# Kernel tuning notes

Hardware: AMD Instinct MI355X
Metric: run time of the kernel (lower is better)

Reference implementation:

```python
import math
import jax, jax.numpy as jnp
from jax import lax
import numpy as np

D_MODEL = 1024
BATCH = 2
SEQ = 8192
DEPTH = 2
DEC_BATCH = 32
DEC_SEQ = 4
PAST_LEN = 16384

N_MIXERS = 4
MIX_W = D_MODEL // N_MIXERS
N_HEADS_MIX = 4
HEAD_DIM = MIX_W // N_HEADS_MIX
DILATIONS = ((128, 1), (512, 4), (2048, 16))
MAX_WINDOW = max(w for w, _ in DILATIONS)
ATTN_BLOCK = 128
N_BUCKETS = 32
MAX_DISTANCE = MAX_WINDOW
MLSTM_CHUNK = 128
HGRN_CHUNK = 16
MLP_CHUNK = 128
D_FF = 4 * D_MODEL
EPS = 1e-6
NEG = -1e30
LB_FLOOR = 1e-30

SPLIT_SIZES = (MIX_W, MIX_W, MIX_W,
               MIX_W, MIX_W, MIX_W, MIX_W, N_HEADS_MIX, N_HEADS_MIX,
               MIX_W, MIX_W,
               MIX_W, MIX_W, MIX_W, MIX_W)
D_IN = sum(SPLIT_SIZES)
SPLIT_POINTS = tuple(int(c) for c in np.cumsum(SPLIT_SIZES)[:-1])


def rmsnorm(x, g):
    xf = x.astype(jnp.float32)
    y = xf * lax.rsqrt(jnp.mean(xf * xf, axis=-1, keepdims=True) + EPS)
    return (y * g.astype(jnp.float32)).astype(x.dtype)


def headnorm(h, g):
    return rmsnorm(h, g.reshape(N_HEADS_MIX, HEAD_DIM))


def rel_bucket(dist):
    max_exact = N_BUCKETS // 2
    d = jnp.maximum(dist, 1).astype(jnp.float32)
    large = max_exact + (jnp.log(d / max_exact) / math.log(MAX_DISTANCE / max_exact)
                         * (N_BUCKETS - max_exact)).astype(jnp.int32)
    large = jnp.clip(large, max_exact, N_BUCKETS - 1)
    return jnp.where(dist < max_exact, dist, large)


def _to_chunks(a, L):
    B, T, H = a.shape[:3]
    a = a.astype(jnp.float32).reshape((B, T // L, L, H) + a.shape[3:])
    return jnp.moveaxis(a, (1, 3), (0, 2))


def _from_chunks(a):
    nc, B, H, L = a.shape[:4]
    a = jnp.moveaxis(a, (0, 2), (1, 3))
    return a.reshape((B, nc * L, H) + a.shape[4:])


def dilated_window_attention(q, k, v, k_past, v_past, rel_bias):
    B, T, H, dh = q.shape
    P = k_past.shape[1]
    pad = MAX_WINDOW - P
    f32 = jnp.float32
    zeros = jnp.zeros((B, pad, H, dh), f32)
    kp = jnp.concatenate([zeros, k_past.astype(f32), k.astype(f32)], axis=1)
    vp = jnp.concatenate([zeros, v_past.astype(f32), v.astype(f32)], axis=1)
    qf = q.astype(f32) * (HEAD_DIM ** -0.5)
    qb = ATTN_BLOCK if T % ATTN_BLOCK == 0 else T
    nb = T // qb
    patterns = []
    for w, d in DILATIONS:
        offs = jnp.arange(w // d + 1, dtype=jnp.int32) * d
        bias = rel_bias[rel_bucket(offs)].T.astype(f32)
        patterns.append((offs, bias))

    def block(s):
        qblk = lax.dynamic_slice_in_dim(qf, s, qb, axis=1)
        qpos = MAX_WINDOW + s + jnp.arange(qb, dtype=jnp.int32)
        lses, outs = [], []
        for offs, bias in patterns:
            idx = qpos[:, None] - offs[None, :]
            kg = jnp.take(kp, idx, axis=1, mode='clip')
            vg = jnp.take(vp, idx, axis=1, mode='clip')
            logits = jnp.einsum('bqhd,bqjhd->bhqj', qblk, kg) + bias[None, :, None, :]
            logits = jnp.where((idx >= pad)[None, None], logits, NEG)
            m = jnp.max(logits, axis=-1, keepdims=True)
            p = jnp.exp(logits - m)
            den = jnp.sum(p, axis=-1)
            o = jnp.einsum('bhqj,bqjhd->bqhd', p, vg) / jnp.transpose(den, (0, 2, 1))[..., None]
            lses.append(jnp.transpose(m[..., 0] + jnp.log(den), (0, 2, 1)))
            outs.append(o)
        wts = jax.nn.softmax(jnp.stack(lses, 0), axis=0)
        return jnp.einsum('pbqh,pbqhd->bqhd', wts, jnp.stack(outs, 0))

    out = lax.map(block, jnp.arange(nb, dtype=jnp.int32) * qb)
    return jnp.moveaxis(out, 0, 1).reshape(B, T, H, dh)


def mlstm_chunkwise(q, k, v, i_pre, log_f, C0, n0, m0):
    B, T, H, dh = q.shape
    L = MLSTM_CHUNK if T % MLSTM_CHUNK == 0 else T
    qc, kc, vc = _to_chunks(q, L), _to_chunks(k, L) * (dh ** -0.5), _to_chunks(v, L)
    ic, fc = _to_chunks(i_pre, L), _to_chunks(log_f, L)
    causal = jnp.tril(jnp.ones((L, L), bool))

    def step(carry, xs):
        C, n, m = carry
        qt, kt, vt, it, ft = xs
        b = jnp.cumsum(ft, axis=-1)
        D = jnp.where(causal, b[..., :, None] - b[..., None, :] + it[..., None, :], NEG)
        g = b + m[..., None]
        m_t = jnp.maximum(g, jnp.max(D, axis=-1))
        Dexp = jnp.exp(D - m_t[..., None])
        gexp = jnp.exp(g - m_t)
        S = jnp.einsum('bhtd,bhsd->bhts', qt, kt) * Dexp
        num = jnp.einsum('bhts,bhsd->bhtd', S, vt) + gexp[..., None] * jnp.einsum('bhvk,bhtk->bhtv', C, qt)
        nq = jnp.sum(S, axis=-1) + gexp * jnp.einsum('bhk,bhtk->bht', n, qt)
        h = num / jnp.maximum(jnp.abs(nq), jnp.exp(-m_t))[..., None]
        m_new = m_t[..., -1]
        wk = jnp.exp(b[..., -1:] - b + it - m_new[..., None])
        dc = jnp.exp(b[..., -1] + m - m_new)
        C_new = dc[..., None, None] * C + jnp.einsum('bhs,bhsv,bhsk->bhvk', wk, vt, kt)
        n_new = dc[..., None] * n + jnp.einsum('bhs,bhsk->bhk', wk, kt)
        return (C_new, n_new, m_new), h

    f32 = jnp.float32
    (C, n, m), h = lax.scan(step, (C0.astype(f32), n0.astype(f32), m0.astype(f32)), (qc, kc, vc, ic, fc))
    return _from_chunks(h), C, n, m


def hgrn2_chunkwise(q, log_f, k, v, S0):
    B, T, H, dk = q.shape
    L = HGRN_CHUNK if T % HGRN_CHUNK == 0 else T
    qc, fc, kc, vc = _to_chunks(q, L), _to_chunks(log_f, L), _to_chunks(k, L), _to_chunks(v, L)
    causal = jnp.tril(jnp.ones((L, L), bool))

    def step(S, xs):
        qt, ft, kt, vt = xs
        b = jnp.cumsum(ft, axis=2)
        diff = jnp.where(causal[..., None], b[:, :, :, None, :] - b[:, :, None, :, :], NEG)
        A = jnp.einsum('bhtd,bhsd,bhtsd->bhts', qt, kt, jnp.exp(diff))
        o = jnp.einsum('bhts,bhsv->bhtv', A, vt) + jnp.einsum('bhtd,bhdv->bhtv', qt * jnp.exp(b), S)
        bL = b[:, :, -1:, :]
        S_new = jnp.exp(bL[:, :, 0, :])[..., None] * S + jnp.einsum('bhsd,bhsv->bhdv', kt * jnp.exp(bL - b), vt)
        return S_new, o

    S, o = lax.scan(step, S0.astype(jnp.float32), (qc, fc, kc, vc))
    return _from_chunks(o), S


def chunk_spatial_gate(u, v, w_s, b_s):
    B, T, H, c = v.shape
    nc = -(-T // MLP_CHUNK)
    Tp = nc * MLP_CHUNK
    vp = jnp.pad(v, ((0, 0), (0, Tp - T), (0, 0), (0, 0))).reshape(B, nc, MLP_CHUNK, H, c)
    w = jnp.where(jnp.tril(jnp.ones((MLP_CHUNK, MLP_CHUNK), bool)), w_s, 0)
    s = jnp.einsum('hts,bnshc->bnthc', w, vp) + b_s.T[None, None, :, :, None]
    return u * s.reshape(B, Tp, H, c)[:, :T]


def layer(x, k_past, v_past, C0, n0, m0, S0, keep,
          w_in, w_out, g_attn, g_mlp, w_up, w_down, b_i, b_f, g_mlstm, g_cv, w_s, b_s, lb, g_hgrn, rel_bias):
    B, T, _ = x.shape
    H, dh = N_HEADS_MIX, HEAD_DIM
    f32 = jnp.float32
    z = rmsnorm(x, g_attn) @ w_in
    aq, ak, av, bq, bk, bv, bo, bi, bf, cu, cv, dq, df, di, dg = jnp.split(z, SPLIT_POINTS, axis=-1)
    heads = lambda a: a.reshape(B, T, H, dh)
    ka, va = heads(ak), heads(av)
    out_a = dilated_window_attention(heads(aq), ka, va, k_past, v_past, rel_bias).reshape(B, T, MIX_W)
    k_keep = jnp.concatenate([k_past.astype(ka.dtype), ka], axis=1)[:, -keep:]
    v_keep = jnp.concatenate([v_past.astype(va.dtype), va], axis=1)[:, -keep:]
    i_pre = bi.astype(f32) + b_i.astype(f32)
    log_fb = jax.nn.log_sigmoid(bf.astype(f32) + b_f.astype(f32))
    hb, C1, n1, m1 = mlstm_chunkwise(heads(bq), heads(bk), heads(bv), i_pre, log_fb, C0, n0, m0)
    out_b = jax.nn.sigmoid(bo.astype(f32)) * headnorm(hb, g_mlstm).reshape(B, T, MIX_W)
    v_rows = heads(rmsnorm(jax.nn.gelu(cv), g_cv))
    out_c = chunk_spatial_gate(heads(jax.nn.gelu(cu)), v_rows, w_s, b_s).reshape(B, T, MIX_W)
    lbf = lb.astype(f32)
    dff = df.astype(f32)
    log_fd = jnp.logaddexp(jnp.log(jnp.maximum(lbf, LB_FLOOR)), jnp.log1p(-lbf) + jax.nn.log_sigmoid(dff))
    kd = (1.0 - lbf) * jax.nn.sigmoid(-dff)
    hd, S1 = hgrn2_chunkwise(heads(dq), heads(log_fd), heads(kd), heads(di), S0)
    out_d = headnorm(hd, g_hgrn).reshape(B, T, MIX_W) * jax.nn.silu(dg.astype(f32))
    mix = jnp.concatenate([out_a.astype(x.dtype), out_b.astype(x.dtype),
                           out_c.astype(x.dtype), out_d.astype(x.dtype)], axis=-1)
    x = x + mix @ w_out
    hm = rmsnorm(x, g_mlp) @ w_up
    x = x + jnp.square(jax.nn.relu(hm)) @ w_down
    return x, k_keep, v_keep, C1, n1, m1, S1, v_rows


def setup_inputs(seed: int = 0) -> dict:
    key = jax.random.key(seed)
    ks = jax.random.split(key, 24)
    H, dh = N_HEADS_MIX, HEAD_DIM
    wb = min(MAX_WINDOW, PAST_LEN)
    nrm = lambda k, shape, s: jax.random.normal(k, shape, jnp.float32) * s
    b_f = jnp.broadcast_to(jnp.linspace(3.0, 6.0, H, dtype=jnp.float32), (DEPTH, H)) + nrm(ks[14], (DEPTH, H), 0.1)
    return {
        'x_prompt': nrm(ks[0], (BATCH, SEQ, D_MODEL), 1.0),
        'x_sample': nrm(ks[1], (DEC_BATCH, DEC_SEQ, D_MODEL), 1.0),
        'cache_k_win': nrm(ks[2], (DEPTH, DEC_BATCH, wb, H, dh), 1.0),
        'cache_v_win': nrm(ks[3], (DEPTH, DEC_BATCH, wb, H, dh), 1.0),
        'state_mlstm_C': nrm(ks[4], (DEPTH, DEC_BATCH, H, dh, dh), 0.1),
        'state_mlstm_n': nrm(ks[5], (DEPTH, DEC_BATCH, H, dh), 0.1),
        'state_mlstm_m': nrm(ks[6], (DEPTH, DEC_BATCH, H), 1.0),
        'state_hgrn_S': nrm(ks[7], (DEPTH, DEC_BATCH, H, dh, dh), 0.5),
        'rel_bias': nrm(ks[8], (N_BUCKETS, H), 0.5),
        'w_in': nrm(ks[9], (DEPTH, D_MODEL, D_IN), D_MODEL ** -0.5),
        'w_out': nrm(ks[10], (DEPTH, D_MODEL, D_MODEL), D_MODEL ** -0.5),
        'g_attn': 1.0 + nrm(ks[11], (DEPTH, D_MODEL), 0.01),
        'g_mlp': 1.0 + nrm(ks[12], (DEPTH, D_MODEL), 0.01),
        'w_up': nrm(ks[13], (DEPTH, D_MODEL, D_FF), D_MODEL ** -0.5),
        'w_down': nrm(ks[15], (DEPTH, D_FF, D_MODEL), D_FF ** -0.5),
        'b_i': nrm(ks[16], (DEPTH, H), 0.1),
        'b_f': b_f,
        'g_mlstm': 1.0 + nrm(ks[17], (DEPTH, MIX_W), 0.01),
        'g_cv': 1.0 + nrm(ks[18], (DEPTH, MIX_W), 0.01),
        'w_s': nrm(ks[19], (DEPTH, H, MLP_CHUNK, MLP_CHUNK), MLP_CHUNK ** -0.5),
        'b_s': 1.0 + nrm(ks[20], (DEPTH, H, MLP_CHUNK), 0.01),
        'hgrn_lb': nrm(ks[21], (DEPTH, MIX_W), 0.5),
        'g_hgrn': 1.0 + nrm(ks[22], (DEPTH, MIX_W), 0.01),
        'g_final': 1.0 + nrm(ks[23], (D_MODEL,), 0.01),
    }


def reference(x_prompt, x_sample, cache_k_win, cache_v_win, state_mlstm_C, state_mlstm_n, state_mlstm_m,
              state_hgrn_S, rel_bias, w_in, w_out, g_attn, g_mlp, w_up, w_down, b_i, b_f, g_mlstm, g_cv,
              w_s, b_s, hgrn_lb, g_hgrn, g_final):
    f32 = jnp.float32
# ... rest of the reference not shown
```

## Files before the change

kernel.hip:

```cpp
#include <hip/hip_runtime.h>
#include <hip/hip_cooperative_groups.h>
#include <cstdio>
#include <cstdint>
namespace cg = cooperative_groups;

namespace pg8 {
#define PG8_LAS __attribute__((address_space(3)))
typedef unsigned short bf16_t;
typedef short bf16x8 __attribute__((ext_vector_type(8)));
typedef float f32x4 __attribute__((ext_vector_type(4)));
typedef unsigned u32x4 __attribute__((ext_vector_type(4)));
constexpr int BM = 256, BK = 64, HALF = 128, HTB = HALF * BK * 2  , STAGE_BYTES = 8 * HTB, NXCD = 8, WGM = 8;

__host__ __device__ __forceinline__ int lds_byte(int r, int c) { const int st = (r >> 4) * 2 + (c >> 5), rr = r & 15, cc = c & 31, ob = rr * 64 + cc * 2; return st * 1024 + (ob ^ (((ob >> 9) & 1) << 5)); }
__host__ __device__ __forceinline__ void stage_rc(int b, int& R, int& C) { const int st = b / 1024, sb = b % 1024, swz = sb ^ (((sb >> 9) & 1) << 5); R = (st >> 1) * 16 + swz / 64; C = (st & 1) * 32 + (swz % 64) / 2; }
__host__ __device__ __forceinline__ int perm32(int rho) { const int n = rho >> 4, i = rho & 15; return 8 * (i >> 2) + 4 * n + (i & 3); }

struct Unit { int pm, pn; };
struct Gemm { const bf16_t* A; const bf16_t* Bt; int M, N, K; };

struct StaticOrder {
    int nM, nN, nwg, G, c;
    __host__ __device__ void init(int M, int N, int G_, int c_) { nM = M / BM; nN = N / BM; nwg = nM * nN; G = G_; c = c_; }
    __host__ __device__ bool next(int i, Unit& u) const {
// ... 227 lines not shown
    return v;
}
DEVI float sum16(float v) {
    v = sum8(v);
    v += __builtin_bit_cast(float, __builtin_amdgcn_update_dpp(0, __builtin_bit_cast(int, v), 0x140, 0xF, 0xF, true));
    return v;
}
DEVI float frcp(float x) { return __builtin_amdgcn_rcpf(x); }
DEVI float sigmoidf_(float x) { return frcp(1.0f + __expf(-x)); }
DEVI float log1pexp_neg(float a) { return __logf(1.0f + __expf(-a)); }
DEVI float log_sigmoid(float x) { return fminf(x, 0.f) - log1pexp_neg(fabsf(x)); }
DEVI float gelu_tanh(float x) { const float u = 0.7978845608028654f * (x + 0.044715f * x * x * x); return x * frcp(1.0f + __expf(-2.0f * u)); }

#define GAS __attribute__((address_space(1)))
struct InPtrs { GAS const float* const __attribute__((address_space(4)))* p; DEVI const float* operator[](int i) const { return (const float*)p[i]; } };
struct ParamsDev { GAS const float* in[N_IN]; GAS float* out; GAS unsigned char* ws; int ph_lo, ph_hi; };
struct Ctx {
    InPtrs in; float* out; unsigned char* ws;
    LAS unsigned char* lds; int tid, lane, wave, G, bid;
    DEVI bf16_t* Z() const { return (bf16_t*)(ws + WS_Z); }
    DEVI bf16_t* MIX() const { return (bf16_t*)(ws + WS_MIX); }
    DEVI bf16_t* Hb() const { return (bf16_t*)(ws + WS_H); }
    DEVI bf16_t* X1() const { return (bf16_t*)(ws + WS_X1); }
    DEVI bf16_t* X2() const { return (bf16_t*)(ws + WS_X2); }
    DEVI float* SSQ() const { return (float*)(ws + WS_SMALL + SM_SSQ); }
    DEVI float* BT() const { return (float*)(ws + WS_SMALL + SM_BT); }
};

DEVI Ctx relaunder(const Ctx& c0) {
    Ctx c = c0; int t = c0.wave * 64 + lane_opaque(); asm volatile("" : "+v"(t)); c.tid = t; c.lane = t & 63; c.wave = c0.wave;
    auto inp = c0.in.p; asm volatile("" : "+s"(inp)); c.in.p = inp; GAS unsigned char* w = (GAS unsigned char*)c0.ws; asm volatile("" : "+s"(w)); c.ws = (unsigned char*)w; GAS float* o = (GAS float*)c0.out; asm volatile("" : "+s"(o)); c.out = (float*)o; return c;
}
constexpr int CW_QUEUE = 4096;
struct WorkQueue {
    unsigned* ctr; int nxt;
    DEVI void prefetch(const Ctx& c) { int t = 0; if (c.wave == 0 && lane_opaque() == 0) t = (int)__hip_atomic_fetch_add(ctr, 1u, __ATOMIC_RELAXED, __HIP_MEMORY_SCOPE_AGENT); nxt = t; }
    DEVI void start(const Ctx& c, unsigned* counter) { ctr = counter; nxt = 0; prefetch(c); }
    DEVI int pop(const Ctx& c) {
        LAS int* slot = (LAS int*)(c.lds + LDS_BYTES - 32);
        __syncthreads();
        if (c.wave == 0 && lane_opaque() == 0) *slot = nxt;
        __syncthreads();
        return *slot;
    }
};

DEVI float row_rs(const float* ssq, int row) {
    const f32x4* p = (const f32x4*)(ssq + (size_t)row * 16); const f32x4 a = p[0], b = p[1], c2 = p[2], d = p[3];
    const float s = ((a[0] + a[1]) + (a[2] + a[3])) + ((b[0] + b[1]) + (b[2] + b[3])) + ((c2[0] + c2[1]) + (c2[2] + c2[3])) + ((d[0] + d[1]) + (d[2] + d[3]));
    return rsqrtf(s * (1.0f / DM) + EPSN);
}
template <int ACT  > struct EpiRowScaleBf16 {
    static constexpr bool PERM = true, WIDE = true, AFTER_DRAIN = false;
    bf16_t* O; int ldc; const float* ssq; LAS unsigned char* stg;
    __device__ __forceinline__ void operator()(const pg8::f32x4 (&acc)[2][2][4][2], const pg8::Unit& u, int wr, int wc, int fr, int fq) const {
        const int row0 = u.pm * 256 + wr * 64 + fr;
        const int lane = fr + 16 * fq, rr = lane >> 3, sg = lane & 7;
        LAS unsigned char* my = stg + (wr * 4 + wc) * 2048;
        float rsv[2];
#pragma unroll
        for (int j = 0; j < 2; ++j) { const int row = row0 + (fq >> 1) * 128 + (2 * (fq & 1) + j) * 16; rsv[j] = row_rs(ssq, row < NTOK ? row : NTOK - 1); }
        bf16_t* obase = O + (size_t)(u.pm * 256 + wr * 64 + rr) * ldc + u.pn * 256 + wc * 64 + sg * 8;
#pragma unroll
        for (int ai = 0; ai < 2; ++ai)
#pragma unroll
            for (int m = 0; m < 4; ++m) {
// ... 580 lines not shown
        float mxs = fmaxf(u0, u1);
#pragma unroll
        for (int o = 1; o < 64; o <<= 1) { const float y = shfl_up_f(mxs, o); if (lane >= o) mxs = fmaxf(mxs, y); }
        float ex = shfl_up_f(mxs, 1); if (lane == 0) ex = NEGV;
        const float c0 = fmaxf(ex, u0), c1 = fmaxf(c0, u1);
        F[2 * lane] = b0; F[2 * lane + 1] = b1; F[128 + 2 * lane] = u0; F[128 + 2 * lane + 1] = u1; F[256 + 2 * lane] = fmaxf(b0 + mprev, b0 + c0); F[256 + 2 * lane + 1] = fmaxf(b1 + mprev, b1 + c1);
        if (lane == 63) { F[704] = b1; F[705] = mxs; }
    }
    __syncthreads();
}
constexpr int ML_V = 0, ML_K = RSTG, ML_F = 2 * RSTG, ML_P = ML_F + 4096;
DEVI void mlstm_chunk_state(const Ctx& c, int layer, int hh, size_t row0, float* Uout, float* nout, float* mout, float* bout) {
    LAS unsigned char* VS = c.lds + ML_V; LAS unsigned char* KS = c.lds + ML_K; LAS float* F = (LAS float*)(c.lds + ML_F); LAS float* NP_ = (LAS float*)(c.lds + ML_P);
    const bf16_t* Z = c.Z(); const int tid = c.tid, lane = c.lane, i = lane & 15, gq = lane >> 4;
    const StageRegs vreg = stage_load(Z + row0 * NZ + ZC_BV + hh * 64, tid), kreg = stage_load(Z + row0 * NZ + ZC_BK + hh * 64, tid);
    GateRegs gr{}; if (c.wave == 0) gr = gate_load(c, layer, row0, hh);
    __syncthreads();
    stage_store(VS, vreg, tid);
    mlstm_scalars(c, F, gr, 0.f);
    const float bL = F[704], umax = F[705];
    { const int tt = tid >> 2, ch = tid & 3; const float wsc = 0.125f * __expf(F[128 + tt] - umax);
#pragma unroll
      for (int e = 0; e < 2; ++e) { float f[8]; unpack8(kreg.v[e], f);
#pragma unroll
          for (int j = 0; j < 8; ++j) f[j] *= wsc;
          union { u32x4 u; bf16x8_t v; } pk; pk.v = pack8(f); *(LAS u32x4*)(KS + tt * 144 + (2 * ch + e) * 16) = pk.u; } }
    __syncthreads();
    { const int mt = c.wave >> 1, nt0 = 2 * (c.wave & 1);
      f32x4 acc0 = (f32x4){0.f, 0.f, 0.f, 0.f}, acc1 = acc0;
#pragma unroll
      for (int ks = 0; ks < 4; ++ks) { const bf16x8_t vf = lds_tfrag(VS, ks, 16 * mt + i, gq), k0 = lds_tfrag(KS, ks, 16 * nt0 + i, gq), k1 = lds_tfrag(KS, ks, 16 * (nt0 + 1) + i, gq);
          acc0 = __builtin_amdgcn_mfma_f32_16x16x32_bf16(vf, k0, acc0, 0, 0, 0); acc1 = __builtin_amdgcn_mfma_f32_16x16x32_bf16(vf, k1, acc1, 0, 0, 0); }
#pragma unroll
      for (int r = 0; r < 4; ++r) { Uout[(16 * mt + 4 * gq + r) * 64 + 16 * nt0 + i] = acc0[r]; Uout[(16 * mt + 4 * gq + r) * 64 + 16 * (nt0 + 1) + i] = acc1[r]; } }
    { const int k = tid & 63, part = tid >> 6; float sum = 0.f;
#pragma unroll
      for (int s = 0; s < 16; ++s) sum += bf2f(*(const LAS unsigned short*)(KS + (16 * part + s) * 144 + k * 2));
      NP_[part * 64 + k] = sum; }
    __syncthreads();
    if (tid < 64) { float sum = 0.f;
#pragma unroll
        for (int p8 = 0; p8 < 8; ++p8) sum += NP_[p8 * 64 + tid];
        nout[tid] = sum; }
    if (tid == 0) { mout[0] = bL + umax; bout[0] = bL; }
}
DEVI void mlstm_chunk_out(const Ctx& c, int layer, int hh, size_t row0, const float* Cp, const float* np, const float* mp_) {
    LAS unsigned char* VS = c.lds + ML_V; LAS float* F = (LAS float*)(c.lds + ML_F);
    const bf16_t* Z = c.Z(); const int tid = c.tid, lane = c.lane, i = lane & 15, gq = lane >> 4, w = c.wave;
    const int t = 16 * w + i;
    const StageRegs vreg = stage_load(Z + row0 * NZ + ZC_BV + hh * 64, tid);
    GateRegs gr{}; if (w == 0) gr = gate_load(c, layer, row0, hh);
    const float npv = (tid >= 128 && tid < 192) ? np[tid - 128] : 0.f;
    const float mprev = mp_[0];
    bf16x8_t qf[2], kfr[8][2];
    { const bf16_t* qp = Z + (row0 + t) * NZ + ZC_BQ + hh * 64 + 8 * gq; qf[0] = *(const bf16x8_t*)qp; qf[1] = *(const bf16x8_t*)(qp + 32); }
#pragma unroll
    for (int kt = 0; kt < 8; ++kt) if (kt <= w) { const bf16_t* kp = Z + (row0 + 16 * kt + i) * NZ + ZC_BK + hh * 64 + 8 * gq; kfr[kt][0] = *(const bf16x8_t*)kp; kfr[kt][1] = *(const bf16x8_t*)(kp + 32); }
    __syncthreads();
    stage_store(VS, vreg, tid);
    if (tid >= 128 && tid < 192) F[640 + tid - 128] = npv;
    mlstm_scalars(c, F, gr, mprev);
    u32x2 bog[4]; f32x4 gmv[4];
#pragma unroll
    for (int dt = 0; dt < 4; ++dt) { const int col = hh * 64 + 16 * dt + 4 * gq; gmv[dt] = *(const f32x4*)(c.in[I_GML] + layer * 256 + col); bog[dt] = *(const u32x2*)(Z + (row0 + t) * NZ + ZC_BO + col); }
    const float bt = F[t], mt_ = F[256 + t], wt = bt - mt_, gI = __expf(bt + mprev - mt_);
    f32x4 s[8]; float nqi = 0.f;
#pragma unroll
    for (int kt = 0; kt < 8; ++kt) {
        s[kt] = (f32x4){0.f, 0.f, 0.f, 0.f};
        if (kt <= w) {
            f32x4 a = (f32x4){0.f, 0.f, 0.f, 0.f};
            a = __builtin_amdgcn_mfma_f32_16x16x32_bf16(kfr[kt][0], qf[0], a, 0, 0, 0);
            a = __builtin_amdgcn_mfma_f32_16x16x32_bf16(kfr[kt][1], qf[1], a, 0, 0, 0);
            const f32x4 uu = *(const LAS f32x4*)(F + 128 + 16 * kt + 4 * gq);
#pragma unroll
            for (int r = 0; r < 4; ++r) { const bool valid = (16 * kt + 4 * gq + r) <= t; const float val = a[r] * 0.125f * __expf(valid ? uu[r] + wt : NEGV); a[r] = val; nqi += val; }
            s[kt] = a;
// ... 57 lines not shown
    SEG[seg * 64 + d] = run;
    __syncthreads();
    float off = 0.f;
    for (int s2 = 0; s2 < seg; ++s2) off += SEG[s2 * 64 + d];
#pragma unroll 4
    for (int tt = 0; tt < 16; ++tt) BC[(16 * seg + tt) * 64 + d] += off;
    __syncthreads();
}
DEVI void hgrn_chunk_state(const Ctx& c, int layer, int hh, size_t row0, float* Uout  , float* dec_out) {
    LAS unsigned char* VS = c.lds + HG_V; LAS unsigned char* KS = c.lds + HG_K; LAS float* BC = (LAS float*)(c.lds + HG_BC);
    const bf16_t* Z = c.Z(); const int tid = c.tid, lane = c.lane, i = lane & 15, gq = lane >> 4;
    const StageRegs vreg = stage_load(Z + row0 * NZ + ZC_DI + hh * 64, tid), freg = stage_load(Z + row0 * NZ + ZC_DF + hh * 64, tid);
    const DecayRegs dr = decay_load(c, layer, hh, row0);
    float lb16[2][8];
#pragma unroll
    for (int e = 0; e < 2; ++e) hgrn_lb8(c, layer, hh * 64 + 8 * (2 * (tid & 3) + e), lb16[e]);
    __syncthreads();
    stage_store(VS, vreg, tid);
    hgrn_cumdecay(c, dr);
    { const int tt = tid >> 2, ch = tid & 3;
#pragma unroll
      for (int e = 0; e < 2; ++e) { const int d0 = 8 * (2 * ch + e); float f[8]; unpack8(freg.v[e], f);
#pragma unroll
          for (int j = 0; j < 8; ++j) { const float lbv = lb16[e][j]; float lfd, kd; hgrn_logf_kd(lbv, __logf(fmaxf(lbv, 1e-30f)), __logf(1.0f - lbv), f[j], lfd, kd);
              f[j] = kd * __expf(BC[127 * 64 + d0 + j] - BC[tt * 64 + d0 + j]); }
          union { u32x4 u; bf16x8_t v; } pk; pk.v = pack8(f); *(LAS u32x4*)(KS + tt * 144 + (2 * ch + e) * 16) = pk.u; } }
    __syncthreads();
    { const int mt = c.wave >> 1, nt0 = 2 * (c.wave & 1);
      f32x4 acc0 = (f32x4){0.f, 0.f, 0.f, 0.f}, acc1 = acc0;
#pragma unroll
      for (int ks = 0; ks < 4; ++ks) { const bf16x8_t vf = lds_tfrag(VS, ks, 16 * mt + i, gq), k0 = lds_tfrag(KS, ks, 16 * nt0 + i, gq), k1 = lds_tfrag(KS, ks, 16 * (nt0 + 1) + i, gq);
          acc0 = __builtin_amdgcn_mfma_f32_16x16x32_bf16(vf, k0, acc0, 0, 0, 0); acc1 = __builtin_amdgcn_mfma_f32_16x16x32_bf16(vf, k1, acc1, 0, 0, 0); }
#pragma unroll
      for (int r = 0; r < 4; ++r) { Uout[(16 * mt + 4 * gq + r) * 64 + 16 * nt0 + i] = acc0[r]; Uout[(16 * mt + 4 * gq + r) * 64 + 16 * (nt0 + 1) + i] = acc1[r]; } }
    if (tid < 64) dec_out[tid] = __expf(BC[127 * 64 + tid]);
}
DEVI void hgrn_chunk_out(const Ctx& c, int layer, int hh, size_t row0, const float* Sst  ) {
    LAS unsigned char* VS = c.lds + HG_V; LAS float* BC = (LAS float*)(c.lds + HG_BC);
    const bf16_t* Z = c.Z(); const int tid = c.tid, lane = c.lane, i = lane & 15, gq = lane >> 4, w = c.wave;
    const int t = 16 * w + i;
    const StageRegs vreg = stage_load(Z + row0 * NZ + ZC_DI + hh * 64, tid);
    const DecayRegs dr = decay_load(c, layer, hh, row0);
    u32x4 qraw[2], dfr[8][2]; f32x4 spr[4][2][2]; u32x2 dgg[4]; f32x4 gmv[4];
#pragma unroll
    for (int ks = 0; ks < 2; ++ks) qraw[ks] = *(const u32x4*)(Z + (row0 + t) * NZ + ZC_DQ + hh * 64 + 32 * ks + 8 * gq);
#pragma unroll
    for (int kt = 0; kt < 8; ++kt) if (kt <= w) {
#pragma unroll
        for (int ks = 0; ks < 2; ++ks) dfr[kt][ks] = *(const u32x4*)(Z + (row0 + 16 * kt + i) * NZ + ZC_DF + hh * 64 + 32 * ks + 8 * gq); }
    float oml[2][8]; bf16x8_t qf1[2], qf2[2];
#pragma unroll
    for (int ks = 0; ks < 2; ++ks) { hgrn_lb8(c, layer, hh * 64 + 32 * ks + 8 * gq, oml[ks]);
#pragma unroll
        for (int j = 0; j < 8; ++j) oml[ks][j] = 1.0f - oml[ks][j]; }
    __syncthreads();
    stage_store(VS, vreg, tid);
    hgrn_cumdecay(c, dr);
#pragma unroll
    for (int ks = 0; ks < 2; ++ks) { float qv[8]; unpack8(qraw[ks], qv); float q1[8], q2[8];
        const f32x4 b0 = *(const LAS f32x4*)(BC + t * 64 + 32 * ks + 8 * gq), b1 = *(const LAS f32x4*)(BC + t * 64 + 32 * ks + 8 * gq + 4);
        f32x4 r0 = (f32x4){0.f, 0.f, 0.f, 0.f}, r1 = r0;
        if (w > 0) { r0 = *(const LAS f32x4*)(BC + (16 * w - 1) * 64 + 32 * ks + 8 * gq); r1 = *(const LAS f32x4*)(BC + (16 * w - 1) * 64 + 32 * ks + 8 * gq + 4); }
#pragma unroll
        for (int j = 0; j < 8; ++j) { const float bj = j < 4 ? b0[j] : b1[j - 4], rj = j < 4 ? r0[j] : r1[j - 4];
            q1[j] = qv[j] * oml[ks][j] * __expf(bj - rj); q2[j] = qv[j] * __expf(bj); }
        qf1[ks] = pack8(q1); qf2[ks] = pack8(q2); }
    f32x4 s[8];
#pragma unroll
// ... 107 lines not shown
    if (it < 2 * PER_T_P) {
        const int kv = it / PER_T_P, r = it % PER_T_P; float* o = c.out + (kv ? O_VWP : O_KWP) + (size_t)layer * 2 * WB * 256 + (size_t)r * 16384; const int zc = kv ? ZC_AV : ZC_AK;
        for (int i = c.tid; i < 4096; i += NTHREADS) { const size_t e = (size_t)r * 16384 + 4 * i; const int b = (int)(e / (WB * 256)), rr = (int)((e / 256) % WB), col = (int)(e % 256);
            const u32x2 u = *(const u32x2*)(Z + ((size_t)b * TSEQ + (TSEQ - WB) + rr) * NZ + zc + col); *(f32x4*)(o + 4 * i) = (f32x4){bflo(u.x), bfhi(u.x), bflo(u.y), bfhi(u.y)}; }
    } else {
        it -= 2 * PER_T_P; const int kv = it / PER_T_S, r = it % PER_T_S; float* o = c.out + (kv ? O_VWS : O_KWS) + (size_t)layer * DECB * WB * 256 + (size_t)r * 16384; const int zc = kv ? ZC_AV : ZC_AK;
        const float* src = c.in[kv ? I_CV : I_CK] + (size_t)layer * DECB * WB * 256;
        if ((r & 31) != 31) {
            const f32x4* s4 = (const f32x4*)(src + (size_t)r * 16384 + DECT * 256); f32x4* o4 = (f32x4*)o; f32x4 v[8];
#pragma unroll
            for (int k = 0; k < 8; ++k) v[k] = __builtin_nontemporal_load(s4 + c.tid + k * NTHREADS);
#pragma unroll
            for (int k = 0; k < 8; ++k) __builtin_nontemporal_store(v[k], o4 + c.tid + k * NTHREADS);
            return;
        }
        for (int i = c.tid; i < 4096; i += NTHREADS) { const size_t e = (size_t)r * 16384 + 4 * i; const int b = (int)(e / (WB * 256)), rr = (int)((e / 256) % WB), col = (int)(e % 256);
            f32x4 val;
            if (rr < WB - DECT) val = *(const f32x4*)(src + ((size_t)b * WB + rr + DECT) * 256 + col);
            else { const u32x2 u = *(const u32x2*)(Z + ((size_t)NPR + b * DECT + (rr - (WB - DECT))) * NZ + zc + col); val = (f32x4){bflo(u.x), bfhi(u.x), bflo(u.y), bfhi(u.y)}; }
            *(f32x4*)(o + 4 * i) = val; }
    }
}
constexpr int N_BIG = 2 * DECB * 8;
DEVI void big_copy_item(const Ctx& c, int layer, int it) {
    const int kv = it >> 8, b = (it >> 3) & 31, j = it & 7, n16 = (j == 7) ? 3 : 4;
    const size_t off = ((size_t)(layer * DECB + b) * WB) * 256 + (size_t)j * 4 * 16384;
    const f32x4* s4 = (const f32x4*)(c.in[kv ? I_CV : I_CK] + off + DECT * 256); f32x4* o4 = (f32x4*)(c.out + (kv ? O_VWS : O_KWS) + off);
    f32x4 v[32];
#pragma unroll
    for (int k = 0; k < 32; ++k) if (k < 8 * n16) v[k] = __builtin_nontemporal_load(s4 + c.tid + k * NTHREADS);
#pragma unroll
    for (int k = 0; k < 32; ++k) if (k < 8 * n16) __builtin_nontemporal_store(v[k], o4 + c.tid + k * NTHREADS);
}
DEVI void phase_mix_local(const Ctx& c0, int layer0, int qslot) {
    WorkQueue q; q.start(c0, (unsigned*)(c0.ws + WS_CTL) + CW_QUEUE + 64 * (2 * layer0) + 64 * 8 * qslot);
    for (;;) {
        const int pos = q.pop(c0);
        if (pos >= 2208) break;
        int it; bool big = false;
        if (pos < 64) it = 1440 + pos;
        else if (pos >= 64 + 102 * 21) { big = true; it = 510 + (pos - (64 + 102 * 21)); }
        else { const int p = pos - 64, g = p / 21, m = p % 21;
            if ((m & 3) == 3) { big = true; it = g * 5 + (m >> 2); }
            else { const int nb = g * 16 + m - ((m + 1) >> 2);
                if (nb < 416) it = nb;
                else { const int p2 = nb - 416, g2 = p2 / 19, m2 = p2 % 19; it = (m2 < 16) ? 416 + g2 * 16 + m2 : 1504 + g2 * 3 + (m2 - 16); } } }
        const Ctx c = relaunder(c0); int layer = layer0; asm volatile("" : "+s"(layer));
        float* MU = (float*)(c.ws + WS_MU); float* HU = (float*)(c.ws + WS_HU);
        if (big || it >= 256) q.prefetch(c);
        if (big) big_copy_item(c, layer, it);
        else if (it < 256) { const int itu = __builtin_amdgcn_readfirstlane(it); const int blk = itu & 31, hh = (itu >> 5) & 3, b = itu >> 7; for (int rp = 0; rp < REP_ATT; ++rp) attn_block_item(c, layer, b, hh, blk, q); }
        else if (it < 384) { for (int rp = 0; rp < REP_GMLP; ++rp) gmlp_chunk_item(c, layer, (size_t)(it - 256) * 128); }
        else if (it < 416) { const int b = it - 384; gmlp_item(c, layer, (size_t)NPR + b * DECT, DECT, c.out + O_CVS + ((size_t)layer * DECB + b) * DECT * 256); }
        else if (it < 928) { const int i2 = it - 416, b = i2 >> 8, hh = (i2 >> 6) & 3, ch = i2 & 63;
            for (int rp = 0; rp < REP_STATE; ++rp) mlstm_chunk_state(c, layer, hh, (size_t)b * TSEQ + ch * 128, MU + (size_t)i2 * 4096, (float*)((char*)MU + REC_N_OFF) + i2 * 64, (float*)((char*)MU + REC_M_OFF) + i2, (float*)((char*)MU + REC_B_OFF) + i2); }
        else if (it < 1440) { const int i2 = it - 928, b = i2 >> 8, hh = (i2 >> 6) & 3, ch = i2 & 63;
            for (int rp = 0; rp < REP_STATE; ++rp) hgrn_chunk_state(c, layer, hh, (size_t)b * TSEQ + ch * 128, HU + (size_t)i2 * 4096, (float*)((char*)HU + REC_N_OFF) + i2 * 64); }
        else if (it < 1504) { const int qh = __builtin_amdgcn_readfirstlane((it - 1440) * 8 + c.wave); const int t = qh & 3, hh = (qh >> 2) & 3, b = qh >> 4; for (int rp = 0; rp < REP_SATT; ++rp) attn_sample_qh(c, layer, b, hh, t); }
        else if (it < 1632) copy_item(c, layer, it - 1504);
        else { const int s = it - 1632; copy_item(c, layer, 128 + (s >> 5) * 1024 + (s & 31) * 32 + 31); }
    }
}

DEVI void phase_scan(const Ctx& c, int layer) {
    float* MU = (float*)(c.ws + WS_MU); float* MCS = (float*)(c.ws + WS_MCS); float* HU = (float*)(c.ws + WS_HU); float* HSS = (float*)(c.ws + WS_HSS);
    const int tid = c.tid; constexpr int GRP = 16;
    for (int it = c.bid; it < 128; it += c.G) {
        const int seq = it >> 3, e = (it & 7) * 512 + tid;
        if (seq < 8) {
            const float* un = (const float*)((const char*)MU + REC_N_OFF); const float* um = (const float*)((const char*)MU + REC_M_OFF); const float* ub = (const float*)((const char*)MU + REC_B_OFF);
            float* csn = (float*)((char*)MCS + REC_N_OFF); float* csm = (float*)((char*)MCS + REC_M_OFF);
            const bool lead = (it & 7) == 0; const bool do_n = lead && tid < 64;
            float C = 0.f, nn = 0.f, m = 0.f;
#pragma unroll 1
            for (int ch0 = 0; ch0 < NCHUNK; ch0 += GRP) {
                const float* up = MU + (size_t)(seq * NCHUNK + ch0) * 4096 + e; float* cp = MCS + (size_t)(seq * NCHUNK + ch0) * 4096 + e; const int item0 = seq * NCHUNK + ch0;
                float u[GRP], nu[GRP], Bv[GRP], mlv[GRP];
#pragma unroll
                for (int q = 0; q < GRP; ++q) { u[q] = up[(size_t)q * 4096]; Bv[q] = ub[item0 + q]; mlv[q] = um[item0 + q]; nu[q] = do_n ? un[(item0 + q) * 64 + tid] : 0.f; }
#pragma unroll
                for (int q = 0; q < GRP; ++q) {
                    cp[(size_t)q * 4096] = C; if (do_n) csn[(item0 + q) * 64 + tid] = nn; if (lead && tid == 0) csm[item0 + q] = m;
                    const float mn = fmaxf(Bv[q] + m, mlv[q]); const float a = __expf(Bv[q] + m - mn), bb = __expf(mlv[q] - mn);
                    C = a * C + bb * u[q]; nn = a * nn + bb * nu[q]; m = mn; }
            }
            c.out[O_CP + ((size_t)layer * 8 + seq) * 4096 + e] = C;
            if (lead && tid == 0) c.out[O_MP + layer * 8 + seq] = m;
            if (do_n) c.out[O_NP + ((size_t)layer * 8 + seq) * 64 + tid] = nn;
        } else {
            const int bh = seq - 8, d = e & 63, v = e >> 6; const float* dec = (const float*)((const char*)HU + REC_N_OFF);
            float S = 0.f;
#pragma unroll 1
            for (int ch0 = 0; ch0 < NCHUNK; ch0 += GRP) {
                const float* up = HU + (size_t)(bh * NCHUNK + ch0) * 4096 + e; float* sp = HSS + (size_t)(bh * NCHUNK + ch0) * 4096 + e; const float* dp = dec + (bh * NCHUNK + ch0) * 64 + d;
                float u[GRP], dd[GRP];
#pragma unroll
                for (int q = 0; q < GRP; ++q) { u[q] = up[(size_t)q * 4096]; dd[q] = dp[q * 64]; }
#pragma unroll
                for (int q = 0; q < GRP; ++q) { sp[(size_t)q * 4096] = S; S = dd[q] * S + u[q]; }
            }
// ... 100 lines not shown
            const unsigned og = xb_add(&bar[XB_TOP], 1u);
            const unsigned tg = og / nx;
            if (og + 1u == (tg + 1u) * nx) xb_add(&bar[XB_TOPGEN], 1u);
            else XB_SPIN(xb_ld(&bar[XB_TOPGEN]) == tg, bar);
            __builtin_amdgcn_fence(__ATOMIC_ACQUIRE, "agent");
            xb_add(&bar[XB_XGEN(b.x)], 1u);
            asm volatile("s_waitcnt vmcnt(0)" ::: "memory");
        } else {
            XB_SPIN(xb_ld(&bar[XB_XGEN(b.x)]) == gen, bar);
            __builtin_amdgcn_fence(__ATOMIC_ACQUIRE, "agent");
            asm volatile("s_waitcnt vmcnt(0)" ::: "memory");
        }
    }
    __syncthreads();
}

constexpr int PH_PER_LAYER = 9;
DEVI Ctx make_ctx(const Params& p, unsigned char* lds_raw, int wave0) {
    int tid_ = wave0 * 64 + lane_opaque(); asm volatile("" : "+v"(tid_));
    const __attribute__((address_space(4))) Params* kp = (const __attribute__((address_space(4))) Params*)__builtin_amdgcn_kernarg_segment_ptr(); asm volatile("" : "+s"(kp));
    const __attribute__((address_space(4))) ParamsDev* kd = (const __attribute__((address_space(4))) ParamsDev*)kp; Ctx c; c.in.p = kd->in; c.out = (float*)kd->out; c.ws = (unsigned char*)kd->ws; c.lds = (LAS unsigned char*)lds_raw; c.tid = tid_; c.lane = c.tid & 63; c.wave = __builtin_amdgcn_readfirstlane(c.tid >> 6); c.G = gridDim.x; c.bid = blockIdx.x;
    return c;
}
template <int SUB> DEVI void run_sub(const Ctx& c, const Params& p, int layer, int qslot = 0) {
    const bf16_t* xin_p = c.X2(); const bf16_t* xin_s = c.X2() + (size_t)NPR * DM;
    if constexpr (SUB == 1) { pg8::Gemm g{c.X2(), (const bf16_t*)(c.ws + WS_WIN) + (size_t)layer * NZ * DM, MPAD, NZ, DM}; pg8::StaticOrder S; S.init(MPAD, NZ, c.G, c.bid);
        EpiRowScaleBf16<0> E{c.Z(), NZ, c.SSQ(), c.lds + EPI_STG}; pg8::gemm_phase<EpiRowScaleBf16<0>, pg8::StaticOrder, true, true>(c.lds, g, S, E, c.tid);
        {
            const int nwg = (MPAD / 256) * (NZ / 256), full = nwg % c.G;
            const int i0 = layer == 0 ? CONV_ITEMS_WIN : CONV_ITEMS_PER_LAYER + CONV_ITEMS_WIN, i1 = layer == 0 ? CONV_ITEMS_PER_LAYER + CONV_ITEMS_WIN : 2 * CONV_ITEMS_PER_LAYER;
            if (full != 0 && c.bid >= full) convert_weights(c, i0, i1, (c.bid - full) * 8 + c.wave, (c.G - full) * 8);
            else if (full == 0) convert_weights(c, i0, i1, c.bid * 8 + c.wave, c.G * 8); } }
    else if constexpr (SUB == 2) phase_mix_local(c, layer, qslot);
    else if constexpr (SUB == 3) phase_scan(c, layer);
    else if constexpr (SUB == 4) phase_mix_out(c, layer, qslot);
    else if constexpr (SUB == 5) { const bf16_t* wt = (const bf16_t*)(c.ws + WS_WOUT) + (size_t)layer * DM * DM;
        { SkEpiResidualNorm se{xin_s, c.X1() + (size_t)NPR * DM, c.SSQ() + (size_t)NPR * 16}; skinny_gemm(c, c.MIX() + (size_t)NPR * DM, wt, DM, DM, se); }
        pg8::Gemm g{c.MIX(), wt, NPR, DM, DM}; pg8::StaticOrder S; S.init(NPR, DM, c.G, c.bid);
        EpiResidualNorm E{xin_p, c.X1(), c.SSQ(), c.lds + EPI_STG}; pg8::gemm_phase<EpiResidualNorm, pg8::StaticOrder, true, true>(c.lds, g, S, E, c.tid); }
    else if constexpr (SUB == 7) { const bf16_t* wt = (const bf16_t*)(c.ws + WS_WUP) + (size_t)layer * FF * DM;
        { SkEpiRelu2 se{c.Hb() + (size_t)NPR * FF, c.SSQ() + (size_t)NPR * 16}; skinny_gemm(c, c.X1() + (size_t)NPR * DM, wt, FF, DM, se); }
        pg8::Gemm g{c.X1(), wt, NPR, FF, DM}; pg8::StaticOrder S; S.init(NPR, FF, c.G, c.bid);
        EpiRowScaleBf16<1> E{c.Hb(), FF, c.SSQ(), c.lds + EPI_STG}; pg8::gemm_phase<EpiRowScaleBf16<1>, pg8::StaticOrder, true, true>(c.lds, g, S, E, c.tid); }
    else if constexpr (SUB == 8) { const bf16_t* wt = (const bf16_t*)(c.ws + WS_WDN) + (size_t)layer * DM * FF;
        { SkEpiResidualNorm se{c.X1() + (size_t)NPR * DM, c.X2() + (size_t)NPR * DM, c.SSQ() + (size_t)NPR * 16}; skinny_gemm(c, c.Hb() + (size_t)NPR * FF, wt, DM, FF, se); }
        pg8::Gemm g{c.Hb(), wt, NPR, DM, FF}; pg8::StaticOrder S; S.init(NPR, DM, c.G, c.bid);
        EpiResidualNorm E{c.X1(), c.X2(), c.SSQ(), c.lds + EPI_STG}; pg8::gemm_phase<EpiResidualNorm, pg8::StaticOrder, true, true>(c.lds, g, S, E, c.tid); }
    else if constexpr (SUB == 9) phase_prologue(c);
    else phase_final(c);
}
template <int SUB> __global__ void __launch_bounds__(NTHREADS, 2) k_sub(Params p, int layer) {
    extern __shared__ __attribute__((aligned(16))) unsigned char lds_raw[];
    const Ctx c = make_ctx(p, lds_raw, __builtin_amdgcn_readfirstlane((int)threadIdx.x >> 6));
    run_sub<SUB>(c, p, layer);
}
template <int SUB> static void launch_sub(const Params& p, int layer, int grid, hipStream_t stream) {
    static bool attr_set = false;
    if (!attr_set) { (void)hipFuncSetAttribute((const void*)k_sub<SUB>, hipFuncAttributeMaxDynamicSharedMemorySize, LDS_BYTES); attr_set = true; }
    hipLaunchKernelGGL(k_sub<SUB>, dim3(grid), dim3(NTHREADS), LDS_BYTES, stream, p, layer);
}

#ifndef REP_A
#define REP_A 1
#endif
#ifndef REP_B
#define REP_B 1
#endif
// ... 13 lines not shown
#define REP_G3 1
#endif
#ifndef REP_G4
#define REP_G4 1
#endif
#ifndef REP_ML
#define REP_ML 1
#endif
#ifndef REP_MO
#define REP_MO 1
#endif
#ifndef REP_BAR
#define REP_BAR 1
#endif
#define GRID_BAR() do { for (int rb_ = 0; rb_ < REP_BAR; ++rb_) { XcdBarrier b_; b_.bar = (unsigned*)(c.ws + WS_CTL); b_.x = xb_xcc_id(); b_.st = (volatile LAS unsigned*)(c.lds + LDS_BYTES - 64); xcd_barrier(b_, wave0 == 0 && lane_opaque() == 0); c = make_ctx(p, lds_raw, wave0); } } while (0)
__global__ void __launch_bounds__(NTHREADS, 2) mk_fwd(Params p) {
    extern __shared__ __attribute__((aligned(16))) unsigned char lds_raw[];
    const int wave0 = __builtin_amdgcn_readfirstlane((int)threadIdx.x >> 6);
    Ctx c = make_ctx(p, lds_raw, wave0);
    volatile LAS unsigned* st = (volatile LAS unsigned*)(c.lds + LDS_BYTES - 64);
    if (c.tid < 16) st[c.tid] = 0u;
    __syncthreads();
    (void)xcd_barrier_post((unsigned*)(c.ws + WS_CTL), st, c.tid == 0);
    c = make_ctx(p, lds_raw, wave0);
    if (p.ph_lo < 0) cg::this_grid().sync();
    for (int rep = 0; rep < REP_D; ++rep) run_sub<9>(c, p, 0);
    GRID_BAR();
#pragma unroll 1
    for (int layer = 0; layer < NLAYER; ++layer) {
        for (int rep = 0; rep < REP_A * REP_G1; ++rep) run_sub<1>(c, p, layer);
        GRID_BAR();
        for (int rep = 0; rep < REP_ML; ++rep) run_sub<2>(c, p, layer, rep);
        GRID_BAR();
        for (int rep = 0; rep < REP_D; ++rep) run_sub<3>(c, p, layer);
        GRID_BAR();
        for (int rep = 0; rep < REP_MO; ++rep) run_sub<4>(c, p, layer, rep);
        GRID_BAR();
        for (int rep = 0; rep < REP_A * REP_G2; ++rep) run_sub<5>(c, p, layer);
        GRID_BAR();
        for (int rep = 0; rep < REP_A * REP_G3; ++rep) run_sub<7>(c, p, layer);
        GRID_BAR();
        for (int rep = 0; rep < REP_A * REP_G4; ++rep) run_sub<8>(c, p, layer);
        GRID_BAR();
    }
    for (int rep = 0; rep < REP_D; ++rep) run_sub<10>(c, p, 0);
}

extern "C" void kernel_launch(void* const* d_in, const int* in_sizes, int n_in, void* d_out, int out_size, void* d_ws, size_t ws_size, hipStream_t stream) {
    static int grid = 0;
    if (grid == 0) {
        if (n_in != N_IN || (size_t)out_size != O_END || ws_size < WS_END) { fprintf(stderr, "kernel_launch: unexpected shapes: n_in %d out %d (want %zu) ws %zu (want %zu)\n", n_in, out_size, (size_t)O_END, ws_size, (size_t)WS_END); grid = -1; return; }
        int dev = 0, cus = 0, per_cu = 0;
        (void)hipGetDevice(&dev); (void)hipDeviceGetAttribute(&cus, hipDeviceAttributeMultiprocessorCount, dev);
        if (hipFuncSetAttribute((const void*)mk_fwd, hipFuncAttributeMaxDynamicSharedMemorySize, LDS_BYTES) != hipSuccess) { fprintf(stderr, "kernel_launch: hipFuncSetAttribute failed\n"); grid = -1; return; }
        if (hipOccupancyMaxActiveBlocksPerMultiprocessor(&per_cu, (const void*)mk_fwd, NTHREADS, LDS_BYTES) != hipSuccess || per_cu < 1) { fprintf(stderr, "kernel_launch: occupancy query says %d blocks per CU\n", per_cu); (void)hipGetLastError(); grid = -1; return; }
        grid = (cus > 0 ? cus : 256);
    }
    if (grid < 0) return;
    (void)hipMemsetAsync((char*)d_ws + WS_CTL, 0, CTL_ZERO_BYTES, stream);
    Params p{};
    for (int i = 0; i < N_IN; ++i) p.in[i] = (const float*)d_in[i];
    p.out = (float*)d_out; p.ws = (unsigned char*)d_ws;
    void* args[] = {&p};
    const hipError_t e = hipLaunchCooperativeKernel((const void*)mk_fwd, dim3(grid), dim3(NTHREADS), args, LDS_BYTES, stream);
    if (e != hipSuccess) fprintf(stderr, "kernel_launch: cooperative launch failed: %s (grid %d)\n", hipGetErrorString(e), grid);
}
```

Baseline: 1.323 ms.

## Fold chunk-state scan into mixer work queue with counter-based handoff

Removes the separate scan phase and its grid barrier by turning each scan item into a work-queue item. A scan item spin-waits on a per-sequence counter that the chunk-state producers bump after writing their outputs with agent-scope atomic stores. The queue ordering is reshuffled so scan items are interleaved after the large items that feed them. This replaces a full grid barrier with finer-grained dependencies, at the cost of spin-waiting, a timeout fallback and a more complex queue mapping.

Measured after the change: 1.301 ms. Within noise of the previous version (-1.7%).

```diff
diff --git a/kernel.hip b/kernel.hip
--- a/kernel.hip
+++ b/kernel.hip
@@ -283,6 +283,23 @@
     auto inp = c0.in.p; asm volatile("" : "+s"(inp)); c.in.p = inp; GAS unsigned char* w = (GAS unsigned char*)c0.ws; asm volatile("" : "+s"(w)); c.ws = (unsigned char*)w; GAS float* o = (GAS float*)c0.out; asm volatile("" : "+s"(o)); c.out = (float*)o; return c;
 }
 constexpr int CW_QUEUE = 4096;
+#define RLX_AGENT __ATOMIC_RELAXED, __HIP_MEMORY_SCOPE_AGENT
+DEVI void wt_f32(float* p, float v) { __hip_atomic_store((GAS unsigned*)p, __float_as_uint(v), RLX_AGENT); }
+DEVI void handoff_publish(const Ctx& c, unsigned* ctr) {
+    asm volatile("s_waitcnt vmcnt(0)" ::: "memory");
+    __syncthreads();
+    if (c.wave == 0 && lane_opaque() == 0) (void)__hip_atomic_fetch_add((GAS unsigned*)ctr, 1u, RLX_AGENT);
+}
+DEVI void handoff_wait(const Ctx& c, unsigned* ctr, unsigned want, unsigned* tmo) {
+    if (c.wave == 0) {
+        if (lane_opaque() == 0) { unsigned sp = 0;
+            while (__hip_atomic_load((GAS unsigned*)ctr, RLX_AGENT) < want) { __builtin_amdgcn_s_sleep(1);
+                if ((++sp & 255u) == 0u) { if (__hip_atomic_load((GAS unsigned*)tmo, RLX_AGENT)) break; if (sp > (1u << 18)) { (void)__hip_atomic_fetch_add((GAS unsigned*)tmo, 1u, RLX_AGENT); break; } } } }
+        __builtin_amdgcn_fence(__ATOMIC_ACQUIRE, "agent");
+        asm volatile("s_waitcnt vmcnt(0)" ::: "memory");
+    }
+    __syncthreads();
+}
 struct WorkQueue {
     unsigned* ctr; int nxt;
     DEVI void prefetch(const Ctx& c) { int t = 0; if (c.wave == 0 && lane_opaque() == 0) t = (int)__hip_atomic_fetch_add(ctr, 1u, __ATOMIC_RELAXED, __HIP_MEMORY_SCOPE_AGENT); nxt = t; }
@@ -929,7 +946,7 @@
       for (int ks = 0; ks < 4; ++ks) { const bf16x8_t vf = lds_tfrag(VS, ks, 16 * mt + i, gq), k0 = lds_tfrag(KS, ks, 16 * nt0 + i, gq), k1 = lds_tfrag(KS, ks, 16 * (nt0 + 1) + i, gq);
           acc0 = __builtin_amdgcn_mfma_f32_16x16x32_bf16(vf, k0, acc0, 0, 0, 0); acc1 = __builtin_amdgcn_mfma_f32_16x16x32_bf16(vf, k1, acc1, 0, 0, 0); }
 #pragma unroll
-      for (int r = 0; r < 4; ++r) { Uout[(16 * mt + 4 * gq + r) * 64 + 16 * nt0 + i] = acc0[r]; Uout[(16 * mt + 4 * gq + r) * 64 + 16 * (nt0 + 1) + i] = acc1[r]; } }
+      for (int r = 0; r < 4; ++r) { wt_f32(Uout + (16 * mt + 4 * gq + r) * 64 + 16 * nt0 + i, acc0[r]); wt_f32(Uout + (16 * mt + 4 * gq + r) * 64 + 16 * (nt0 + 1) + i, acc1[r]); } }
     { const int k = tid & 63, part = tid >> 6; float sum = 0.f;
 #pragma unroll
       for (int s = 0; s < 16; ++s) sum += bf2f(*(const LAS unsigned short*)(KS + (16 * part + s) * 144 + k * 2));
@@ -938,8 +955,8 @@
     if (tid < 64) { float sum = 0.f;
 #pragma unroll
         for (int p8 = 0; p8 < 8; ++p8) sum += NP_[p8 * 64 + tid];
-        nout[tid] = sum; }
-    if (tid == 0) { mout[0] = bL + umax; bout[0] = bL; }
+        wt_f32(nout + tid, sum); }
+    if (tid == 0) { wt_f32(mout, bL + umax); wt_f32(bout, bL); }
 }
 DEVI void mlstm_chunk_out(const Ctx& c, int layer, int hh, size_t row0, const float* Cp, const float* np, const float* mp_) {
     LAS unsigned char* VS = c.lds + ML_V; LAS float* F = (LAS float*)(c.lds + ML_F);
@@ -1063,8 +1080,8 @@
       for (int ks = 0; ks < 4; ++ks) { const bf16x8_t vf = lds_tfrag(VS, ks, 16 * mt + i, gq), k0 = lds_tfrag(KS, ks, 16 * nt0 + i, gq), k1 = lds_tfrag(KS, ks, 16 * (nt0 + 1) + i, gq);
           acc0 = __builtin_amdgcn_mfma_f32_16x16x32_bf16(vf, k0, acc0, 0, 0, 0); acc1 = __builtin_amdgcn_mfma_f32_16x16x32_bf16(vf, k1, acc1, 0, 0, 0); }
 #pragma unroll
-      for (int r = 0; r < 4; ++r) { Uout[(16 * mt + 4 * gq + r) * 64 + 16 * nt0 + i] = acc0[r]; Uout[(16 * mt + 4 * gq + r) * 64 + 16 * (nt0 + 1) + i] = acc1[r]; } }
-    if (tid < 64) dec_out[tid] = __expf(BC[127 * 64 + tid]);
+      for (int r = 0; r < 4; ++r) { wt_f32(Uout + (16 * mt + 4 * gq + r) * 64 + 16 * nt0 + i, acc0[r]); wt_f32(Uout + (16 * mt + 4 * gq + r) * 64 + 16 * (nt0 + 1) + i, acc1[r]); } }
+    if (tid < 64) wt_f32(dec_out + tid, __expf(BC[127 * 64 + tid]));
 }
 DEVI void hgrn_chunk_out(const Ctx& c, int layer, int hh, size_t row0, const float* Sst  ) {
     LAS unsigned char* VS = c.lds + HG_V; LAS float* BC = (LAS float*)(c.lds + HG_BC);
@@ -1238,17 +1255,23 @@
 #pragma unroll
     for (int k = 0; k < 32; ++k) if (k < 8 * n16) __builtin_nontemporal_store(v[k], o4 + c.tid + k * NTHREADS);
 }
+DEVI void scan_item(const Ctx& c, int layer, int it);
+constexpr int IT_SCAN = 4000;
 DEVI void phase_mix_local(const Ctx& c0, int layer0, int qslot) {
+    unsigned* seqctr = (unsigned*)(c0.ws + WS_CTL) + CW_QUEUE + 64 * (48 + 16 * layer0) + 64 * 32 * qslot;
+    unsigned* tmo = (unsigned*)(c0.ws + WS_CTL) + 128;
     WorkQueue q; q.start(c0, (unsigned*)(c0.ws + WS_CTL) + CW_QUEUE + 64 * (2 * layer0) + 64 * 8 * qslot);
     for (;;) {
         const int pos = q.pop(c0);
-        if (pos >= 2208) break;
+        if (pos >= 64 + 102 * 20 + 232) break;
         int it; bool big = false;
         if (pos < 64) it = 1440 + pos;
-        else if (pos >= 64 + 102 * 21) { big = true; it = 510 + (pos - (64 + 102 * 21)); }
-        else { const int p = pos - 64, g = p / 21, m = p % 21;
-            if ((m & 3) == 3) { big = true; it = g * 5 + (m >> 2); }
-            else { const int nb = g * 16 + m - ((m + 1) >> 2);
+        else if (pos >= 64 + 102 * 20) { const int t = pos - (64 + 102 * 20);
+            if (t < 208) { if (t & 1) { big = true; it = 408 + (t >> 1); } else it = IT_SCAN + (t >> 1); }
+            else it = IT_SCAN + 104 + (t - 208); }
+        else { const int p = pos - 64, g = p / 20, m = p % 20;
+            if (m % 5 == 4) { big = true; it = g * 4 + m / 5; }
+            else { const int nb = g * 16 + m - m / 5;
                 if (nb < 416) it = nb;
                 else { const int p2 = nb - 416, g2 = p2 / 19, m2 = p2 % 19; it = (m2 < 16) ? 416 + g2 * 16 + m2 : 1504 + g2 * 3 + (m2 - 16); } } }
         const Ctx c = relaunder(c0); int layer = layer0; asm volatile("" : "+s"(layer));
@@ -1259,19 +1282,22 @@
         else if (it < 384) { for (int rp = 0; rp < REP_GMLP; ++rp) gmlp_chunk_item(c, layer, (size_t)(it - 256) * 128); }
         else if (it < 416) { const int b = it - 384; gmlp_item(c, layer, (size_t)NPR + b * DECT, DECT, c.out + O_CVS + ((size_t)layer * DECB + b) * DECT * 256); }
         else if (it < 928) { const int i2 = it - 416, b = i2 >> 8, hh = (i2 >> 6) & 3, ch = i2 & 63;
-            for (int rp = 0; rp < REP_STATE; ++rp) mlstm_chunk_state(c, layer, hh, (size_t)b * TSEQ + ch * 128, MU + (size_t)i2 * 4096, (float*)((char*)MU + REC_N_OFF) + i2 * 64, (float*)((char*)MU + REC_M_OFF) + i2, (float*)((char*)MU + REC_B_OFF) + i2); }
+            for (int rp = 0; rp < REP_STATE; ++rp) mlstm_chunk_state(c, layer, hh, (size_t)b * TSEQ + ch * 128, MU + (size_t)i2 * 4096, (float*)((char*)MU + REC_N_OFF) + i2 * 64, (float*)((char*)MU + REC_M_OFF) + i2, (float*)((char*)MU + REC_B_OFF) + i2);
+            handoff_publish(c, seqctr + 64 * (i2 >> 6)); }
         else if (it < 1440) { const int i2 = it - 928, b = i2 >> 8, hh = (i2 >> 6) & 3, ch = i2 & 63;
-            for (int rp = 0; rp < REP_STATE; ++rp) hgrn_chunk_state(c, layer, hh, (size_t)b * TSEQ + ch * 128, HU + (size_t)i2 * 4096, (float*)((char*)HU + REC_N_OFF) + i2 * 64); }
+            for (int rp = 0; rp < REP_STATE; ++rp) hgrn_chunk_state(c, layer, hh, (size_t)b * TSEQ + ch * 128, HU + (size_t)i2 * 4096, (float*)((char*)HU + REC_N_OFF) + i2 * 64);
+            handoff_publish(c, seqctr + 64 * (8 + (i2 >> 6))); }
         else if (it < 1504) { const int qh = __builtin_amdgcn_readfirstlane((it - 1440) * 8 + c.wave); const int t = qh & 3, hh = (qh >> 2) & 3, b = qh >> 4; for (int rp = 0; rp < REP_SATT; ++rp) attn_sample_qh(c, layer, b, hh, t); }
+        else if (it >= IT_SCAN) { const int si = __builtin_amdgcn_readfirstlane(it - IT_SCAN); handoff_wait(c, seqctr + 64 * (si >> 3), 64u * REP_STATE, tmo); scan_item(c, layer, si); }
         else if (it < 1632) copy_item(c, layer, it - 1504);
         else { const int s = it - 1632; copy_item(c, layer, 128 + (s >> 5) * 1024 + (s & 31) * 32 + 31); }
     }
 }
 
-DEVI void phase_scan(const Ctx& c, int layer) {
+DEVI void scan_item(const Ctx& c, int layer, int it) {
     float* MU = (float*)(c.ws + WS_MU); float* MCS = (float*)(c.ws + WS_MCS); float* HU = (float*)(c.ws + WS_HU); float* HSS = (float*)(c.ws + WS_HSS);
     const int tid = c.tid; constexpr int GRP = 16;
-    for (int it = c.bid; it < 128; it += c.G) {
+    {
         const int seq = it >> 3, e = (it & 7) * 512 + tid;
         if (seq < 8) {
             const float* un = (const float*)((const char*)MU + REC_N_OFF); const float* um = (const float*)((const char*)MU + REC_M_OFF); const float* ub = (const float*)((const char*)MU + REC_B_OFF);
@@ -1438,7 +1464,6 @@
             if (full != 0 && c.bid >= full) convert_weights(c, i0, i1, (c.bid - full) * 8 + c.wave, (c.G - full) * 8);
             else if (full == 0) convert_weights(c, i0, i1, c.bid * 8 + c.wave, c.G * 8); } }
     else if constexpr (SUB == 2) phase_mix_local(c, layer, qslot);
-    else if constexpr (SUB == 3) phase_scan(c, layer);
     else if constexpr (SUB == 4) phase_mix_out(c, layer, qslot);
     else if constexpr (SUB == 5) { const bf16_t* wt = (const bf16_t*)(c.ws + WS_WOUT) + (size_t)layer * DM * DM;
         { SkEpiResidualNorm se{xin_s, c.X1() + (size_t)NPR * DM, c.SSQ() + (size_t)NPR * 16}; skinny_gemm(c, c.MIX() + (size_t)NPR * DM, wt, DM, DM, se); }
@@ -1518,8 +1543,6 @@
         GRID_BAR();
         for (int rep = 0; rep < REP_ML; ++rep) run_sub<2>(c, p, layer, rep);
         GRID_BAR();
-        for (int rep = 0; rep < REP_D; ++rep) run_sub<3>(c, p, layer);
-        GRID_BAR();
         for (int rep = 0; rep < REP_MO; ++rep) run_sub<4>(c, p, layer, rep);
         GRID_BAR();
         for (int rep = 0; rep < REP_A * REP_G2; ++rep) run_sub<5>(c, p, layer);
```
